# Kernel tuning notes

Measured on AMD Instinct MI355X. Metric: run time of the kernel, lower is better.

The kernel has to match this reference:

```python
import math
import jax, jax.numpy as jnp
from jax import lax

D_MODEL = 1024
BATCH = 16
SEQ = 2048
DEPTH = 4

N_MIXERS = 3
D_INNER = D_MODEL
HEAD_DIM = 128
HGRN_HEADS = D_INNER // HEAD_DIM
HGRN_CHUNK = 64
MOBA_HEADS = D_INNER // HEAD_DIM
MOBA_BLOCK = 256
MOBA_TOPK = 3
MOBA_QCHUNK = 32
ROPE_THETA = 10000.0
S5_GROUP = 16
S5_GROUPS = D_INNER // S5_GROUP
S5_STATE = 64
DEEPNORM_ALPHA = (2 * DEPTH) ** 0.25
DEEPNORM_BETA = (8 * DEPTH) ** -0.25
LN_EPS = 1e-5
RMS_EPS = 1e-6
NEG = -1e30


def layer_norm(x, g, b):
    xf = x.astype(jnp.float32)
    mu = jnp.mean(xf, axis=-1, keepdims=True)
    var = jnp.mean(jnp.square(xf - mu), axis=-1, keepdims=True)
    y = (xf - mu) * lax.rsqrt(var + LN_EPS) * g.astype(jnp.float32) + b.astype(jnp.float32)
    return y.astype(x.dtype)


def hgrn2_lower_bounds(lb_logits):
    sm = jax.nn.softmax(lb_logits.astype(jnp.float32), axis=0)
    return jnp.cumsum(sm, axis=0) - sm[0:1]


def hgrn2_chunk_scan(q, k, v, logf):
    bsz, s, h, dk = q.shape
    dv = v.shape[-1]
    n = s // HGRN_CHUNK

    def to_chunks(t):
        return t.reshape(bsz, n, HGRN_CHUNK, h, t.shape[-1]).transpose(1, 0, 3, 2, 4)

    causal = jnp.tril(jnp.ones((HGRN_CHUNK, HGRN_CHUNK), dtype=bool))

    def step(state, inp):
        qc, kc, vc, gc = inp
        bcum = jnp.cumsum(gc, axis=2)
        diff = bcum[:, :, :, None, :] - bcum[:, :, None, :, :]
        decay = jnp.exp(jnp.where(causal[:, :, None], diff, -jnp.inf))
        scores = jnp.einsum('bhtk,bhtsk,bhsk->bhts', qc, decay, kc)
        o = jnp.einsum('bhts,bhsv->bhtv', scores, vc) + \
            jnp.einsum('bhtk,bhkv->bhtv', qc * jnp.exp(bcum), state)
        b_last = bcum[:, :, -1:, :]
        state = jnp.exp(b_last[:, :, 0, :])[..., None] * state + \
            jnp.einsum('bhsk,bhsv->bhkv', kc * jnp.exp(b_last - bcum), vc)
        return state, o

    state0 = jnp.zeros((bsz, h, dk, dv), jnp.float32)
    _, o = lax.scan(step, state0, (to_chunks(q), to_chunks(k), to_chunks(v), to_chunks(logf)))
    return o.transpose(1, 0, 3, 2, 4).reshape(bsz, s, h, dv)


def hgrn2_mixer(x, w_in, norm_g, w_out, lb):
    bsz, s, _ = x.shape
    q, zf, v, gate = jnp.split(x @ w_in, 4, axis=-1)
    shp = (bsz, s, HGRN_HEADS, HEAD_DIM)
    q = jax.nn.silu(q.astype(jnp.float32)).reshape(shp)
    v = v.astype(jnp.float32).reshape(shp)
    lbh = lb.reshape(HGRN_HEADS, HEAD_DIM)
    f = lbh + (1.0 - lbh) * jax.nn.sigmoid(zf.astype(jnp.float32).reshape(shp))
    logf = jnp.log(f)
    k = -jnp.expm1(logf)
    o = hgrn2_chunk_scan(q, k, v, logf)
    o = o * lax.rsqrt(jnp.mean(jnp.square(o), -1, keepdims=True) + RMS_EPS) * \
        norm_g.astype(jnp.float32).reshape(HGRN_HEADS, HEAD_DIM)
    o = o.reshape(bsz, s, D_INNER) * jax.nn.silu(gate.astype(jnp.float32))
    return o.astype(x.dtype) @ w_out


def rope(t, cos, sin):
    half = t.shape[-1] // 2
    t1, t2 = t[..., :half], t[..., half:]
    return jnp.concatenate([t1 * cos - t2 * sin, t2 * cos + t1 * sin], axis=-1)


def moba_attention(q, k, v):
    bsz, h, s, d = q.shape
    nb = -(-s // MOBA_BLOCK)
    s_pad = nb * MOBA_BLOCK
    pad = ((0, 0), (0, 0), (0, s_pad - s), (0, 0))
    qb = jnp.pad(q, pad).reshape(bsz, h, nb, MOBA_BLOCK, d)
    kb = jnp.pad(k, pad).reshape(bsz, h, nb, MOBA_BLOCK, d)
    vb = jnp.pad(v, pad).reshape(bsz, h, nb, MOBA_BLOCK, d)

    k_mean = jnp.mean(kb, axis=3)
    gate = jnp.einsum('bhtd,bhnd->bhtn', q, k_mean)
    q_blk = jnp.arange(s) // MOBA_BLOCK
    past = jnp.arange(nb)[None, :] < q_blk[:, None]
    gate = jnp.where(past, gate, -jnp.inf)
    topk = min(MOBA_TOPK, nb)
    top_val, top_idx = lax.top_k(gate, topk)
    sel_valid = jnp.isfinite(top_val)

    nqc = s // MOBA_QCHUNK

    def to_qchunks(t):
        return t.reshape(bsz, h, nqc, MOBA_QCHUNK, t.shape[-1]).transpose(0, 2, 1, 3, 4) \
            .reshape(bsz * nqc, h, MOBA_QCHUNK, t.shape[-1])

    b_ids = jnp.repeat(jnp.arange(bsz), nqc)
    h_ids = jnp.arange(h)[:, None, None]

    def past_chunk(args):
        qc, ic, mc, bi = args
        kg = kb[bi][h_ids, ic]
        vg = vb[bi][h_ids, ic]
        sc = jnp.einsum('hqd,hqjsd->hqjs', qc, kg)
        sc = jnp.where(mc[..., None], sc, NEG)
        m = jnp.max(sc, axis=(2, 3))
        p = jnp.exp(sc - m[..., None, None]) * mc[..., None]
        return m, jnp.sum(p, axis=(2, 3)), jnp.einsum('hqjs,hqjsd->hqd', p, vg)

    m_p, l_p, acc_p = lax.map(past_chunk, (to_qchunks(q), to_qchunks(top_idx),
                                           to_qchunks(sel_valid), b_ids))
    m_p = m_p.reshape(bsz, nqc, h, MOBA_QCHUNK).transpose(0, 2, 1, 3).reshape(bsz, h, s)
    l_p = l_p.reshape(bsz, nqc, h, MOBA_QCHUNK).transpose(0, 2, 1, 3).reshape(bsz, h, s)
    acc_p = acc_p.reshape(bsz, nqc, h, MOBA_QCHUNK, d).transpose(0, 2, 1, 3, 4).reshape(bsz, h, s, d)

    causal = jnp.tril(jnp.ones((MOBA_BLOCK, MOBA_BLOCK), dtype=bool))
    s_o = jnp.where(causal, jnp.einsum('bhnqd,bhnsd->bhnqs', qb, kb), NEG)
    m_o = jnp.max(s_o, axis=-1)
    p_o = jnp.exp(s_o - m_o[..., None])
    l_o = jnp.sum(p_o, axis=-1).reshape(bsz, h, s_pad)[:, :, :s]
    acc_o = jnp.einsum('bhnqs,bhnsd->bhnqd', p_o, vb).reshape(bsz, h, s_pad, d)[:, :, :s]
    m_o = m_o.reshape(bsz, h, s_pad)[:, :, :s]

    m = jnp.maximum(m_p, m_o)
    a_p = jnp.exp(m_p - m)
    a_o = jnp.exp(m_o - m)
    return (acc_p * a_p[..., None] + acc_o * a_o[..., None]) / (l_p * a_p + l_o * a_o)[..., None]


def moba_mixer(x, w_in, w_out):
    bsz, s, _ = x.shape
    q, k, v, gate = jnp.split(x @ w_in, 4, axis=-1)
    shp = (bsz, s, MOBA_HEADS, HEAD_DIM)
    q = q.astype(jnp.float32).reshape(shp)
    k = k.astype(jnp.float32).reshape(shp)
    v = v.astype(jnp.float32).reshape(shp)
    pos = jnp.arange(s, dtype=jnp.float32)
    inv_freq = 1.0 / (ROPE_THETA ** (jnp.arange(0, HEAD_DIM, 2, dtype=jnp.float32) / HEAD_DIM))
    ang = pos[:, None] * inv_freq[None, :]
    cos, sin = jnp.cos(ang)[:, None, :], jnp.sin(ang)[:, None, :]
    q = rope(q, cos, sin) * (HEAD_DIM ** -0.5)
    k = rope(k, cos, sin)
    o = moba_attention(q.transpose(0, 2, 1, 3), k.transpose(0, 2, 1, 3), v.transpose(0, 2, 1, 3))
    o = o.transpose(0, 2, 1, 3).reshape(bsz, s, D_INNER) * jax.nn.silu(gate.astype(jnp.float32))
    return o.astype(x.dtype) @ w_out


def s5_mixer(x, w_in, a_re, a_im, log_dt, b_re, b_im, c_re, c_im, d_skip, w_glu, b_glu, w_out):
    bsz, s, _ = x.shape
    u, gate = jnp.split(x @ w_in, 2, axis=-1)
    u32 = u.astype(jnp.float32)
    ar, ai = a_re.astype(jnp.float32), a_im.astype(jnp.float32)
    dt = jnp.exp(log_dt.astype(jnp.float32))[:, None]
    mag = jnp.exp(dt * ar)
    abar_re, abar_im = mag * jnp.cos(dt * ai), mag * jnp.sin(dt * ai)
    nr, ni = abar_re - 1.0, abar_im
    den = ar * ar + ai * ai
    z_re = (nr * ar + ni * ai) / den
    z_im = (ni * ar - nr * ai) / den
    br, bi = b_re.astype(jnp.float32), b_im.astype(jnp.float32)
    bbar_re = z_re[..., None] * br - z_im[..., None] * bi
    bbar_im = z_re[..., None] * bi + z_im[..., None] * br
    cr, ci = c_re.astype(jnp.float32), c_im.astype(jnp.float32)

    def combine(e1, e2):
        a1r, a1i, b1r, b1i = e1
        a2r, a2i, b2r, b2i = e2
        return (a2r * a1r - a2i * a1i, a2r * a1i + a2i * a1r,
                a2r * b1r - a2i * b1i + b2r, a2r * b1i + a2i * b1r + b2i)

    def scan_one(u_b):
        bu_re = jnp.einsum('gph,sgh->sgp', bbar_re, u_b)
        bu_im = jnp.einsum('gph,sgh->sgp', bbar_im, u_b)
        ar_s = jnp.broadcast_to(abar_re, bu_re.shape)
        ai_s = jnp.broadcast_to(abar_im, bu_re.shape)
        _, _, hr, hi = lax.associative_scan(combine, (ar_s, ai_s, bu_re, bu_im), axis=0)
        return jnp.einsum('ghp,sgp->sgh', cr, hr) - jnp.einsum('ghp,sgp->sgh', ci, hi)

    y = lax.map(scan_one, u32.reshape(bsz, s, S5_GROUPS, S5_GROUP)).reshape(bsz, s, D_INNER)
    y = y + d_skip.astype(jnp.float32) * u32
    y = jax.nn.gelu(y)
    y = y * jax.nn.sigmoid(y @ w_glu.astype(jnp.float32) + b_glu.astype(jnp.float32))
    y = y * jax.nn.silu(gate.astype(jnp.float32))
    return y.astype(x.dtype) @ w_out


def setup_inputs(seed: int = 0) -> dict:
    key = jax.random.key(seed)
    keys = iter(jax.random.split(key, 64))
    f32 = jnp.float32

    def nrm(shape, scale):
        return jax.random.normal(next(keys), shape, f32) * scale

    inp = {}
    inp["x"] = nrm((BATCH, SEQ, D_MODEL), 1.0)
    inp["hgrn_lower_bounds"] = nrm((DEPTH, D_INNER), 0.1)
    w_out_scale = DEEPNORM_BETA * D_INNER ** -0.5
    for i in range(DEPTH):
        kind = i % N_MIXERS
        p = f"l{i}_"
        if kind == 0:
            inp[p + "w_in"] = nrm((D_MODEL, 4 * D_INNER), D_MODEL ** -0.5)
            inp[p + "norm_g"] = 1.0 + nrm((D_INNER,), 0.02)
            inp[p + "w_out"] = nrm((D_INNER, D_MODEL), w_out_scale)
        elif kind == 1:
            inp[p + "w_in"] = nrm((D_MODEL, 4 * D_INNER), D_MODEL ** -0.5)
            inp[p + "w_out"] = nrm((D_INNER, D_MODEL), w_out_scale)
        else:
            inp[p + "w_in"] = nrm((D_MODEL, 2 * D_INNER), D_MODEL ** -0.5)
            inp[p + "a_re"] = -0.5 + nrm((S5_GROUPS, S5_STATE), 0.01)
            inp[p + "a_im"] = math.pi * jnp.broadcast_to(jnp.arange(S5_STATE, dtype=f32), (S5_GROUPS, S5_STATE)) \
                + nrm((S5_GROUPS, S5_STATE), 0.01)
            inp[p + "log_dt"] = jax.random.uniform(next(keys), (S5_GROUPS,), f32,
                                                   minval=math.log(1e-3), maxval=math.log(1e-1))
            inp[p + "b_re"] = nrm((S5_GROUPS, S5_STATE, S5_GROUP), (2 * S5_GROUP) ** -0.5)
            inp[p + "b_im"] = nrm((S5_GROUPS, S5_STATE, S5_GROUP), (2 * S5_GROUP) ** -0.5)
            inp[p + "c_re"] = nrm((S5_GROUPS, S5_GROUP, S5_STATE), (2 * S5_STATE) ** -0.5)
            inp[p + "c_im"] = nrm((S5_GROUPS, S5_GROUP, S5_STATE), (2 * S5_STATE) ** -0.5)
            inp[p + "d"] = nrm((D_INNER,), 1.0)
            inp[p + "w_glu"] = nrm((D_INNER, D_INNER), D_INNER ** -0.5)
            inp[p + "b_glu"] = nrm((D_INNER,), 0.01)
            inp[p + "w_out"] = nrm((D_INNER, D_MODEL), w_out_scale)
        inp[p + "ln_g"] = 1.0 + nrm((D_MODEL,), 0.02)
        inp[p + "ln_b"] = nrm((D_MODEL,), 0.01)
    return inp


def reference(x, hgrn_lower_bounds,
              l0_w_in, l0_norm_g, l0_w_out, l0_ln_g, l0_ln_b,
              l1_w_in, l1_w_out, l1_ln_g, l1_ln_b,
# ... rest of the reference not shown
```

## Files before the change

kernel.hip:

```cpp
#include <hip/hip_runtime.h>
#include <hip/hip_cooperative_groups.h>
#include <cstdio>
namespace cg = cooperative_groups;

#ifndef MODE_SINGLE
#define MODE_SINGLE 1
#endif
#ifndef EN_L0
#define EN_L0 1
#endif
#ifndef EN_L1
#define EN_L1 1
#endif
#ifndef EN_L2
#define EN_L2 1
#endif
#ifndef EN_L3
#define EN_L3 1
#endif

#ifndef PHMASK
#define PHMASK 0x3ffff
#endif
#define PH_ON(k) (((PHMASK) >> (k)) & 1)
#define LAS __attribute__((address_space(3)))
typedef unsigned short bf16_t;
typedef short bf16x8 __attribute__((ext_vector_type(8)));
typedef float f32x4 __attribute__((ext_vector_type(4)));
typedef unsigned u32x4 __attribute__((ext_vector_type(4)));
typedef unsigned u32x2 __attribute__((ext_vector_type(2)));

constexpr int SEQ = 2048, DM = 1024, NTOK = 32768;
constexpr int LDS_BYTES = 152576 + 16;
constexpr float ALPHA = 1.681792830507429f;
constexpr int NPHASE = 18;

struct P {
    const float* x; const float* lbl;
    const float* w_in[4]; const float* w_out[4]; const float* ln_g[4]; const float* ln_b[4]; const float* norm_g[4];
    const float *a_re, *a_im, *log_dt, *b_re, *b_im, *c_re, *c_im, *dskip, *w_glu, *b_glu;
    float* out;
    bf16_t* wt_in[4]; bf16_t* wt_out[4]; bf16_t* wt_glu;
    bf16_t* xb; float* xf; bf16_t* s[4];
    float* lb; float* rope; float* kmean; float* a16; float* lnx; unsigned* lncnt; unsigned* bar; bf16_t* ab; bf16_t* xlo;
    bf16_t* s5w1; bf16_t* s5t; bf16_t* s5w2;
    int ph_lo, ph_hi;
};

__device__ __forceinline__ unsigned pk(float lo, float hi) { unsigned r; asm("v_cvt_pk_bf16_f32 %0, %1, %2" : "=v"(r) : "v"(lo), "v"(hi)); return r; }
__device__ __forceinline__ bf16_t f2bf(float v) { return (bf16_t)(pk(v, 0.f) & 0xffffu); }
__device__ __forceinline__ float bf2f(bf16_t u) { return __uint_as_float(((unsigned)u) << 16); }
__device__ __forceinline__ float blo(unsigned w) { return __uint_as_float(w << 16); }
__device__ __forceinline__ float bhi(unsigned w) { return __uint_as_float(w & 0xffff0000u); }
__device__ __forceinline__ u32x4 pack8(f32x4 a, f32x4 b) { u32x4 w; w.x = pk(a[0], a[1]); w.y = pk(a[2], a[3]); w.z = pk(b[0], b[1]); w.w = pk(b[2], b[3]); return w; }
__device__ __forceinline__ u32x2 pack4(f32x4 a) { u32x2 w; w.x = pk(a[0], a[1]); w.y = pk(a[2], a[3]); return w; }
__device__ __forceinline__ float sigmoidf_(float v) { return __builtin_amdgcn_rcpf(1.0f + __builtin_amdgcn_exp2f(-1.4426950408889634f * v)); }
__device__ __forceinline__ float siluf_(float v) { return v * __builtin_amdgcn_rcpf(1.0f + __builtin_amdgcn_exp2f(-1.4426950408889634f * v)); }
__device__ __forceinline__ float geluf_(float v) { const float u = -2.3022081943418046f * (v + 0.044715f * v * v * v); return v * __builtin_amdgcn_rcpf(1.0f + __builtin_amdgcn_exp2f(u)); }
__device__ __forceinline__ float xmax_16_32(float x) {
    auto a = __builtin_amdgcn_permlane16_swap(__float_as_uint(x), __float_as_uint(x), false, false);
    const float y = fmaxf(__uint_as_float(a[0]), __uint_as_float(a[1]));
    auto b = __builtin_amdgcn_permlane32_swap(__float_as_uint(y), __float_as_uint(y), false, false);
    return fmaxf(__uint_as_float(b[0]), __uint_as_float(b[1]));
}
__device__ __forceinline__ float xsum_16_32(float x) {
    auto a = __builtin_amdgcn_permlane16_swap(__float_as_uint(x), __float_as_uint(x), false, false);
    const float y = __uint_as_float(a[0]) + __uint_as_float(a[1]);
    auto b = __builtin_amdgcn_permlane32_swap(__float_as_uint(y), __float_as_uint(y), false, false);
    return __uint_as_float(b[0]) + __uint_as_float(b[1]);
}
__device__ __forceinline__ f32x4 mfma16(bf16x8 a, bf16x8 b, f32x4 c) { return __builtin_amdgcn_mfma_f32_16x16x32_bf16(a, b, c, 0, 0, 0); }


#define XB_TMO      128
#define XB_XCNT(j)  (256  + 64 * (j))
#define XB_XSUB(j)  (1280 + 64 * (j))
#define XB_XGEN(j)  (2304 + 64 * (j))
// ... 347 lines not shown
                    r1[2] = blo(yv.w) * sigmoidf_(z1[2]) * blo(gv.w); r1[3] = bhi(yv.w) * sigmoidf_(z1[3]) * bhi(gv.w);
                    *(u32x4*)(o + off) = pack8(r0, r1);
                }
            }
    }
};

struct EpiOut {
    static constexpr bool PERM = false, AFTER_DRAIN = false;
    const float* res; float* t; int use_acc;
    __device__ __forceinline__ void operator()(const AccT& acc, int pm, int pn, int wr, int wc, int fr, int fq) const {
        const int row0 = pm * 256 + wr * 64 + fr, col0 = pn * 256 + wc * 32 + 4 * fq;
#pragma unroll
        for (int ai = 0; ai < 2; ++ai)
#pragma unroll
            for (int m = 0; m < 4; ++m) {
                const size_t ro = (size_t)(row0 + ai * 128 + m * 16) * DM + col0;
#pragma unroll
                for (int bj = 0; bj < 2; ++bj)
#pragma unroll
                    for (int n = 0; n < 2; ++n) {
                        const size_t off = ro + bj * 128 + n * 16;
                        const f32x4 r = *(const f32x4*)(res + off);
                        f32x4 a = acc[ai][bj][m][n]; if (!use_acc) a = (f32x4){0.f, 0.f, 0.f, 0.f};
                        *(f32x4*)(t + off) = r * ALPHA + a;
                    }
            }
    }
};


struct EpiOutLn {
    static constexpr bool PERM = false, AFTER_DRAIN = true;
    const float* res; float* dst; bf16_t* xb; bf16_t* xlo; const float* g; const float* bb; float* X; unsigned* cnt; int pm_off, use_acc, last, split_in;
    __device__ __forceinline__ void operator()(const AccT&, int, int, int, int, int, int) const {}
    __device__ __forceinline__ void fused(AccT& acc, int pm, int pn, int wr, int wc, int fr, int fq, LAS unsigned char* lds) const {
        const int tid = threadIdx.x;
        LAS float* part = (LAS float*)(lds + 131072);
        LAS float* stat = (LAS float*)(lds + 131072 + 8192);
        const int gpm = pm_off + pm;
        const int row0 = gpm * 256 + wr * 64 + fr, col0 = pn * 256 + wc * 32 + 4 * fq;
#pragma unroll
        for (int ai = 0; ai < 2; ++ai)
#pragma unroll
            for (int m = 0; m < 4; ++m) {
                const size_t ro = (size_t)(row0 + ai * 128 + m * 16) * DM + col0;
                float s1 = 0.f, s2 = 0.f;
#pragma unroll
                for (int bj = 0; bj < 2; ++bj) {
                    f32x4 rr[2];
                    if (split_in) {
                        const size_t os = ro - 4 * fq + 4 * (fq & 2) + bj * 128 + (fq & 1) * 16;
                        const u32x4 hi = *(const u32x4*)(xb + os), lo = *(const u32x4*)(xlo + os);
                        const f32x4 q0 = (f32x4){blo(hi.x) + blo(lo.x), bhi(hi.x) + bhi(lo.x), blo(hi.y) + blo(lo.y), bhi(hi.y) + bhi(lo.y)};
                        const f32x4 q1 = (f32x4){blo(hi.z) + blo(lo.z), bhi(hi.z) + bhi(lo.z), blo(hi.w) + blo(lo.w), bhi(hi.w) + bhi(lo.w)};
#pragma unroll
                        for (int i = 0; i < 4; ++i) {
                            const auto sw = __builtin_amdgcn_permlane16_swap(__float_as_uint(q0[i]), __float_as_uint(q1[i]), false, false);
                            rr[0][i] = __uint_as_float(sw[0]); rr[1][i] = __uint_as_float(sw[1]);
                        }
                    } else {
                        rr[0] = *(const f32x4*)(res + ro + bj * 128); rr[1] = *(const f32x4*)(res + ro + bj * 128 + 16);
                    }
#pragma unroll
                    for (int n = 0; n < 2; ++n) {
                        f32x4 t = rr[n] * ALPHA; if (use_acc) t += acc[ai][bj][m][n];
                        acc[ai][bj][m][n] = t;
                        s1 += (t[0] + t[1]) + (t[2] + t[3]); s2 += (t[0] * t[0] + t[1] * t[1]) + (t[2] * t[2] + t[3] * t[3]);
                    }
                }
                s1 += __shfl_xor(s1, 16); s1 += __shfl_xor(s1, 32); s2 += __shfl_xor(s2, 16); s2 += __shfl_xor(s2, 32);
                if (fq == 0) { const int rl = ai * 128 + wr * 64 + m * 16 + fr; part[(rl * 4 + wc) * 2] = s1; part[(rl * 4 + wc) * 2 + 1] = s2; }
            }
        __syncthreads();
        if (tid < 256) {
            const float S = (part[(tid * 4 + 0) * 2] + part[(tid * 4 + 1) * 2]) + (part[(tid * 4 + 2) * 2] + part[(tid * 4 + 3) * 2]);
            const float Q = (part[(tid * 4 + 0) * 2 + 1] + part[(tid * 4 + 1) * 2 + 1]) + (part[(tid * 4 + 2) * 2 + 1] + part[(tid * 4 + 3) * 2 + 1]);
            float* xp = X + ((size_t)(gpm * 4 + pn) * 256 + tid) * 2;
            __hip_atomic_store(xp, S, __ATOMIC_RELAXED, __HIP_MEMORY_SCOPE_AGENT); __hip_atomic_store(xp + 1, Q, __ATOMIC_RELAXED, __HIP_MEMORY_SCOPE_AGENT);
        }
        asm volatile("s_waitcnt vmcnt(0)" ::: "memory");
        __syncthreads();
        if (tid == 0) {
            __hip_atomic_fetch_add(cnt + gpm, 1u, __ATOMIC_RELAXED, __HIP_MEMORY_SCOPE_AGENT);
            unsigned it = 0;
            while (__hip_atomic_load(cnt + gpm, __ATOMIC_RELAXED, __HIP_MEMORY_SCOPE_AGENT) < 4u && ++it < (1u << 22)) __builtin_amdgcn_s_sleep(1);
        }
        __syncthreads();
        if (tid < 256) {
            float S = 0.f, Q = 0.f;
#pragma unroll
            for (int p2 = 0; p2 < 4; ++p2) { const float* xp = X + ((size_t)(gpm * 4 + p2) * 256 + tid) * 2;
                S += __hip_atomic_load(xp, __ATOMIC_RELAXED, __HIP_MEMORY_SCOPE_AGENT); Q += __hip_atomic_load(xp + 1, __ATOMIC_RELAXED, __HIP_MEMORY_SCOPE_AGENT); }
            const float mean = S * (1.0f / 1024.0f); const float var = fmaxf(Q * (1.0f / 1024.0f) - mean * mean, 0.f);
            stat[tid * 2] = mean; stat[tid * 2 + 1] = 1.0f / sqrtf(var + 1e-5f);
        }
        __syncthreads();
        f32x4 gq[2][2], bq4[2][2];
#pragma unroll
        for (int bj = 0; bj < 2; ++bj)
#pragma unroll
            for (int n = 0; n < 2; ++n) { gq[bj][n] = *(const f32x4*)(g + col0 + bj * 128 + n * 16); bq4[bj][n] = *(const f32x4*)(bb + col0 + bj * 128 + n * 16); }
#pragma unroll
        for (int ai = 0; ai < 2; ++ai)
#pragma unroll
            for (int m = 0; m < 4; ++m) {
                const int rl = ai * 128 + wr * 64 + m * 16 + fr;
                const float mean = stat[rl * 2], rstd = stat[rl * 2 + 1];
                const size_t ro = (size_t)(row0 + ai * 128 + m * 16) * DM + col0;
#pragma unroll
                for (int bj = 0; bj < 2; ++bj) {
                    u32x2 yb[2], yl[2];
#pragma unroll
                    for (int n = 0; n < 2; ++n) {
                        const f32x4 y = (acc[ai][bj][m][n] - mean) * rstd * gq[bj][n] + bq4[bj][n];
                        if (last) *(f32x4*)(dst + ro + bj * 128 + n * 16) = y;
                        yb[n] = pack4(y);
                        const f32x4 yr = (f32x4){y[0] - blo(yb[n].x), y[1] - bhi(yb[n].x), y[2] - blo(yb[n].y), y[3] - bhi(yb[n].y)};
                        yl[n] = pack4(yr);
                    }
                    if (!last) {
                        const size_t os = ro - 4 * fq + 4 * (fq & 2) + bj * 128 + (fq & 1) * 16;
                        const auto sx = __builtin_amdgcn_permlane16_swap(yb[0].x, yb[1].x, false, false);
                        const auto sy = __builtin_amdgcn_permlane16_swap(yb[0].y, yb[1].y, false, false);
                        *(u32x4*)(xb + os) = (u32x4){sx[0], sy[0], sx[1], sy[1]};
                        const auto lx = __builtin_amdgcn_permlane16_swap(yl[0].x, yl[1].x, false, false);
                        const auto ly = __builtin_amdgcn_permlane16_swap(yl[0].y, yl[1].y, false, false);
                        *(u32x4*)(xlo + os) = (u32x4){lx[0], ly[0], lx[1], ly[1]};
                    }
                }
            }
        __syncthreads();
    }
};

__device__ __forceinline__ void transpose_w(const float* w, int N, bf16_t* wt, int moba, int gw, int nw, int lane) {
    const int nbn = N >> 3, nitems = nbn * 16;
    const int nl = lane & 7, kl = lane >> 3;
    for (int it = gw; it < nitems; it += nw) {
        const int nb = it % nbn, kb = it / nbn;
        const int n = nb * 8 + nl, k0 = kb * 64 + kl * 8;
        float f[8];
#pragma unroll
        for (int i = 0; i < 8; ++i) f[i] = w[(size_t)(k0 + i) * N + n];
        int np = n;
        if (moba && n < 2048) { const int d = n & 127; np = (n & ~127) + ((d & 63) << 1) + (d >> 6); }
        u32x4 o; o.x = pk(f[0], f[1]); o.y = pk(f[2], f[3]); o.z = pk(f[4], f[5]); o.w = pk(f[6], f[7]);
        *(u32x4*)(wt + (size_t)np * 1024 + k0) = o;
    }
}

__device__ __forceinline__ void s5_setup(const P& p, int g, LAS unsigned char* lds) {
    LAS float* apr = (LAS float*)lds;
    LAS float* api = apr + 17 * 64;
    LAS float* bbr = api + 17 * 64;
    LAS float* bbi = bbr + 1024;
    LAS float* ccr = bbi + 1024;
    LAS float* cci = ccr + 1024;
    LAS float* Kt = cci + 1024;
    const int tid = threadIdx.x;
    __syncthreads();
// ... 27 lines not shown
    }
    __syncthreads();
    bf16_t* W1 = p.s5w1 + (size_t)g * 32768; bf16_t* T = p.s5t + (size_t)g * 65536; bf16_t* W2 = p.s5w2 + (size_t)g * 32768;
    for (int e = tid; e < 32768; e += 512) {
        const int n = e >> 8, kk = e & 255, j = kk >> 4, h = kk & 15, pp = n & 63;
        const float pr = apr[(15 - j) * 64 + pp], pi = api[(15 - j) * 64 + pp], br = bbr[pp * 16 + h], bi = bbi[pp * 16 + h];
        W1[e] = f2bf(n < 64 ? pr * br - pi * bi : pr * bi + pi * br);
    }
    for (int e = tid; e < 65536; e += 512) {
        const int n = e >> 8, kk = e & 255, j = n >> 4, hp = n & 15, j2 = kk >> 4, h = kk & 15;
        T[e] = f2bf(j2 <= j ? Kt[(j - j2) * 256 + hp * 16 + h] : 0.0f);
    }
    for (int e = tid; e < 32768; e += 512) {
        const int n = e >> 7, kk = e & 127, j = n >> 4, hp = n & 15, pp = kk & 63;
        const float pr = apr[(j + 1) * 64 + pp], pi = api[(j + 1) * 64 + pp], cr = ccr[hp * 64 + pp], ci = cci[hp * 64 + pp];
        W2[e] = f2bf(kk < 64 ? cr * pr - ci * pi : -(cr * pi + ci * pr));
    }
    __syncthreads();
}

__device__ __forceinline__ void prologue(const P& p, LAS unsigned char* lds) {
    const int tid = threadIdx.x, lane = tid & 63;
    const int gw = blockIdx.x * 8 + (tid >> 6), nw = gridDim.x * 8;
    const int gt = blockIdx.x * 512 + tid, ntot = gridDim.x * 512;
    for (int c = gt; c < 1024; c += ntot) {
        const float a0 = p.lbl[c], a1 = p.lbl[1024 + c], a2 = p.lbl[2048 + c], a3 = p.lbl[3072 + c];
        const float mx = fmaxf(fmaxf(a0, a1), fmaxf(a2, a3));
        const float e0 = expf(a0 - mx), e1 = expf(a1 - mx), e2 = expf(a2 - mx), e3 = expf(a3 - mx);
        const float inv = 1.0f / (e0 + e1 + e2 + e3);
        p.lb[c] = 0.0f; p.lb[1024 + c] = e1 * inv; p.lb[2048 + c] = (e1 + e2) * inv; p.lb[3072 + c] = (e1 + e2 + e3) * inv;
    }
    for (int e = gt; e < 16 * 8 * 8 * 128; e += ntot) p.kmean[e] = 0.0f;
    for (int e = gt; e < 512; e += ntot) p.lncnt[e] = 0u;
    for (size_t e = (size_t)gt; e < (size_t)NTOK * DM / 8; e += ntot) {
        const f32x4 a = *(const f32x4*)(p.x + e * 8), b = *(const f32x4*)(p.x + e * 8 + 4);
        *(u32x4*)(p.xb + e * 8) = pack8(a, b);
    }
    transpose_w(p.w_in[0], 4096, p.wt_in[0], 0, gw, nw, lane);
    transpose_w(p.w_out[0], 1024, p.wt_out[0], 0, gw, nw, lane);
}
__device__ __forceinline__ void prologue_b(const P& p, int wg, int nwg, LAS unsigned char* lds) {
    const int tid = threadIdx.x, lane = tid & 63;
    const int gw = wg * 8 + (tid >> 6), nw = nwg * 8;
    const int gt = wg * 512 + tid, ntot = nwg * 512;
    for (int g = wg; g < 64; g += nwg) s5_setup(p, g, lds);
    for (int e = gt; e < SEQ * 64; e += ntot) {
        const int pos = e >> 6, i = e & 63;
        const float inv_freq = 1.0f / powf(10000.0f, (float)(2 * i) / 128.0f);
        const float ang = (float)pos * inv_freq;
        p.rope[e] = cosf(ang); p.rope[SEQ * 64 + e] = sinf(ang);
    }
    transpose_w(p.w_in[1], 4096, p.wt_in[1], 1, gw, nw, lane);
    transpose_w(p.w_in[2], 2048, p.wt_in[2], 0, gw, nw, lane);
    transpose_w(p.w_in[3], 4096, p.wt_in[3], 0, gw, nw, lane);
    for (int l = 1; l < 4; ++l) transpose_w(p.w_out[l], 1024, p.wt_out[l], 0, gw, nw, lane);
    transpose_w(p.w_glu, 1024, p.wt_glu, 0, gw, nw, lane);
}

__device__ __forceinline__ void ln_phase(const P& p, int layer) {
    const int tid = threadIdx.x, lane = tid & 63;
    const int gw = blockIdx.x * 8 + (tid >> 6), nw = gridDim.x * 8;
    const float* g = p.ln_g[layer]; const float* bb = p.ln_b[layer];
    f32x4 gv[4], bv[4];
#pragma unroll
    for (int r = 0; r < 4; ++r) { gv[r] = *(const f32x4*)(g + r * 256 + lane * 4); bv[r] = *(const f32x4*)(bb + r * 256 + lane * 4); }
    const bool last = layer == 3;
// ... 7 lines not shown
#pragma unroll
        for (int r = 0; r < 4; ++r) s += v[r][0] + v[r][1] + v[r][2] + v[r][3];
#pragma unroll
        for (int o = 32; o >= 1; o >>= 1) s += __shfl_xor(s, o);
        const float mu = s * (1.0f / 1024.0f);
        float q = 0.f;
#pragma unroll
        for (int r = 0; r < 4; ++r) { v[r] = v[r] - mu; q += v[r][0] * v[r][0] + v[r][1] * v[r][1] + v[r][2] * v[r][2] + v[r][3] * v[r][3]; }
#pragma unroll
        for (int o = 32; o >= 1; o >>= 1) q += __shfl_xor(q, o);
        const float rstd = 1.0f / sqrtf(q * (1.0f / 1024.0f) + 1e-5f);
#pragma unroll
        for (int r = 0; r < 4; ++r) {
            const f32x4 y = v[r] * rstd * gv[r] + bv[r];
            *(f32x4*)(dst + (size_t)row * DM + r * 256 + lane * 4) = y;
            if (!last) *(u32x2*)(p.xb + (size_t)row * DM + r * 256 + lane * 4) = pack4(y);
        }
    }
}

__device__ __forceinline__ void hgrn_scan(const P& p, int layer, LAS unsigned char* lds) {
    const int tid = threadIdx.x, w = tid >> 6, lane = tid & 63, lr = lane & 15, lq = lane >> 4;
    LAS bf16_t* qd = (LAS bf16_t*)(lds);
    LAS bf16_t* kd = (LAS bf16_t*)(lds + 17408);
    LAS bf16_t* keT = (LAS bf16_t*)(lds + 34816);
    LAS bf16_t* vT = (LAS bf16_t*)(lds + 53248);
    LAS bf16_t* Pm = (LAS bf16_t*)(lds + 71680);
    LAS bf16_t* stT = (LAS bf16_t*)(lds + 80896);
    LAS float* qsum = (LAS float*)(lds + 115712);
    LAS float* dl = (LAS float*)(lds + 117760);
    LAS float* em = (LAS float*)(lds + 118272);
    LAS float* osm = (LAS float*)(lds + 118784);
    const float* fb = p.out;
    const bf16_t* qg = p.s[0]; const bf16_t* vg = p.s[2]; const bf16_t* sgg = p.s[3]; bf16_t* ab = p.ab;
    const int ek = tid & 127, etq = tid >> 7;
    const int vs = tid >> 3, vv0 = (tid & 7) * 16;
    for (int item = blockIdx.x; item < 128; item += gridDim.x) {
        const int b = item >> 3, h = item & 7;
        f32x4 st[8];
#pragma unroll
        for (int i = 0; i < 8; ++i) st[i] = (f32x4){0.f, 0.f, 0.f, 0.f};
        f32x4 ngv[4];
#pragma unroll
        for (int i = 0; i < 4; ++i) ngv[i] = *(const f32x4*)(p.norm_g[layer] + h * 128 + vv0 + i * 4);
        float fv[16]; bf16_t qv[16]; u32x4 vr0, vr1, gr0, gr1;
#define HG_LOAD(c_) do { const size_t _r0 = (size_t)b * SEQ + (c_) * 64; \
            _Pragma("unroll") for (int i = 0; i < 16; ++i) { const size_t o = (_r0 + etq * 16 + i) * DM + h * 128 + ek; fv[i] = fb[o]; qv[i] = qg[o]; } \
            const size_t _vo = (_r0 + vs) * DM + h * 128 + vv0; \
            vr0 = *(const u32x4*)(vg + _vo); vr1 = *(const u32x4*)(vg + _vo + 8); gr0 = *(const u32x4*)(sgg + _vo); gr1 = *(const u32x4*)(sgg + _vo + 8); } while (0)
        HG_LOAD(0);
        for (int c = 0; c < 32; ++c) {
            const size_t vo = ((size_t)b * SEQ + c * 64 + vs) * DM + h * 128 + vv0;
            float cp[16];
            {
                float run = 1.0f;
#pragma unroll
                for (int i = 0; i < 16; ++i) { run *= fv[i]; cp[i] = run; }
                qsum[etq * 128 + ek] = run;
            }
            __syncthreads();
            {
                const float q0 = qsum[ek], q1 = qsum[128 + ek], q2 = qsum[256 + ek], q3 = qsum[384 + ek];
                const float pre = etq == 0 ? 1.0f : (etq == 1 ? q0 : (etq == 2 ? q0 * q1 : q0 * q1 * q2));
                const float mref = q0 * q1, blast = mref * (q2 * q3);
                const float invm = 1.0f / mref;
                unsigned kev[8];
#pragma unroll
// ... 76 lines not shown
            __syncthreads();
            {
                f32x4 x4[4];
#pragma unroll
                for (int i = 0; i < 4; ++i) x4[i] = *(const LAS f32x4*)(osm + vs * 132 + vv0 + i * 4);
                float ss = 0.f;
#pragma unroll
                for (int i = 0; i < 4; ++i) ss += x4[i][0] * x4[i][0] + x4[i][1] * x4[i][1] + x4[i][2] * x4[i][2] + x4[i][3] * x4[i][3];
                ss += __shfl_xor(ss, 1); ss += __shfl_xor(ss, 2); ss += __shfl_xor(ss, 4);
                const float rstd = 1.0f / sqrtf(ss * (1.0f / 128.0f) + 1e-6f);
                const unsigned gw_[8] = {gc0.x, gc0.y, gc0.z, gc0.w, gc1.x, gc1.y, gc1.z, gc1.w};
                unsigned ow[8];
#pragma unroll
                for (int i = 0; i < 4; ++i) {
                    const f32x4 y = x4[i] * rstd * ngv[i];
                    ow[2 * i] = pk(y[0] * blo(gw_[2 * i]), y[1] * bhi(gw_[2 * i]));
                    ow[2 * i + 1] = pk(y[2] * blo(gw_[2 * i + 1]), y[3] * bhi(gw_[2 * i + 1]));
                }
                *(u32x4*)(ab + vo) = (u32x4){ow[0], ow[1], ow[2], ow[3]};
                *(u32x4*)(ab + vo + 8) = (u32x4){ow[4], ow[5], ow[6], ow[7]};
            }
        }
#undef HG_LOAD
        __syncthreads();
    }
}

__device__ __forceinline__ void moba_block(const P& p, int b, int h, int n, LAS unsigned char* lds) {
    int tid = threadIdx.x; asm volatile("" : "+v"(tid));
    const int w = tid >> 6, lane = tid & 63, lr = lane & 15, lq = lane >> 4;
    LAS float* km = (LAS float*)lds;
    LAS bf16_t* ks_ = (LAS bf16_t*)(lds + 4096);
    LAS bf16_t* vT = (LAS bf16_t*)(lds + 4096 + 17408);
    const bf16_t* qg = p.s[0]; const bf16_t* kg = p.s[1]; const bf16_t* vg = p.s[2]; const bf16_t* sgg = p.s[3]; bf16_t* ab = p.ab;
    const size_t rowb = (size_t)b * SEQ;
    bf16x8 Qf[2][4];
#pragma unroll
    for (int qt = 0; qt < 2; ++qt)
#pragma unroll
        for (int kx = 0; kx < 4; ++kx) Qf[qt][kx] = *(const bf16x8*)(qg + (rowb + n * 256 + w * 32 + qt * 16 + lr) * DM + h * 128 + kx * 32 + lq * 8);
    const int ntiles = (n + 1) * 4;
    const bf16_t* vtg = vg + (size_t)((b * 8 + h) * 128) * SEQ;
    u32x4 pk_[2], pv_[2];
#define MB_LOAD(ti) do { const int _blk = (ti) >> 2; const int _j = _blk == 0 ? n : _blk - 1; const size_t _kb = (size_t)_j * 256 + ((ti) & 3) * 64; \
        _Pragma("unroll") for (int r = 0; r < 2; ++r) { const int ci = tid + 512 * r; \
            pk_[r] = *(const u32x4*)(kg + (rowb + _kb + (ci >> 4)) * DM + h * 128 + (ci & 15) * 8); \
            pv_[r] = *(const u32x4*)(vtg + (size_t)(ci >> 3) * SEQ + _kb + (ci & 7) * 8); } } while (0)
#define MB_STORE(bufi) do { LAS bf16_t* _ks = ks_ + (bufi) * 32768; LAS bf16_t* _vt = _ks + 64 * 136; \
        _Pragma("unroll") for (int r = 0; r < 2; ++r) { const int ci = tid + 512 * r; \
            *(LAS u32x4*)(_ks + (ci >> 4) * 136 + (ci & 15) * 8) = pk_[r]; *(LAS u32x4*)(_vt + (ci >> 3) * 72 + (ci & 7) * 8) = pv_[r]; } } while (0)
    u32x4 pk2[2], pv2[2];
    MB_LOAD(0);
    pk2[0] = pk_[0]; pk2[1] = pk_[1]; pv2[0] = pv_[0]; pv2[1] = pv_[1];
    MB_LOAD(1);
    float kmv[2];
#pragma unroll
    for (int r = 0; r < 2; ++r) kmv[r] = (tid + 512 * r < n * 128) ? p.kmean[(size_t)((b * 8 + h) * 8) * 128 + tid + 512 * r] : 0.f;
    __syncthreads();
    LAS bf16_t* km16 = (LAS bf16_t*)lds;
#pragma unroll
    for (int r = 0; r < 2; ++r) if (tid + 512 * r < n * 128) km16[tid + 512 * r] = f2bf(kmv[r]);
    __syncthreads();
    unsigned sel[2];
#pragma unroll
    for (int qt = 0; qt < 2; ++qt) {
        f32x4 gacc = (f32x4){0.f, 0.f, 0.f, 0.f};
#pragma unroll
// ... 222 lines not shown
#pragma unroll
                for (int r = 0; r < 8; ++r) { const int ci = tid + 512 * r; t4[r] = *(const u32x4*)(T + (unsigned)((128 + (ci >> 5)) * 256 + (ci & 31) * 8)); }
#pragma unroll
                for (int r = 0; r < 4; ++r) { const int ci = tid + 512 * r; w4[r] = *(const u32x4*)(W2 + (unsigned)((128 + (ci >> 4)) * 128 + (ci & 15) * 8)); }
#pragma unroll
                for (int nt = 0; nt < 8; ++nt) { uu[nt] = *(const u32x2*)(up); up += 16; asm volatile("" : "+v"(up)); }
            }
#pragma unroll
            for (int r = 0; r < 8; ++r) { const int ci = tid + 512 * r; *(LAS u32x4*)(Tl + (ci >> 5) * 264 + (ci & 31) * 8) = t4[r]; }
#pragma unroll
            for (int r = 0; r < 4; ++r) { const int ci = tid + 512 * r; *(LAS u32x4*)(SA + (ci >> 4) * 136 + (ci & 15) * 8) = w4[r]; }
            __syncthreads();
#pragma unroll
            for (int n8 = 0; n8 < 8; ++n8) {
                f32x4 y = (f32x4){0.f, 0.f, 0.f, 0.f};
#pragma unroll
                for (int ks = 0; ks < 8; ++ks) if (ks <= ((hh * 8 + n8) >> 1)) y = mfma16(*(const LAS bf16x8*)(Tl + (n8 * 16 + lr) * 264 + ks * 32 + lq * 8), Uf[ks], y);
#pragma unroll
                for (int ks = 0; ks < 4; ++ks) y = mfma16(*(const LAS bf16x8*)(SA + (n8 * 16 + lr) * 136 + ks * 32 + lq * 8), Hf[ks], y);
                const u32x2 u2 = uu[n8];
                f32x4 r;
                r[0] = geluf_(y[0] + d4[0] * blo(u2.x)); r[1] = geluf_(y[1] + d4[1] * bhi(u2.x));
                r[2] = geluf_(y[2] + d4[2] * blo(u2.y)); r[3] = geluf_(y[3] + d4[3] * bhi(u2.y));
                *(u32x2*)(yp) = pack4(r); yp += DM; asm volatile("" : "+v"(yp));
                __builtin_amdgcn_sched_barrier(0);
            }
        }
        __syncthreads();
    }
}

__device__ __forceinline__ void g2_phase(const P& p, int layer, int en, LAS unsigned char* lds) {
    for (int half = 0; half < 2; ++half) {
        EpiOutLn E; E.res = p.x; E.dst = p.out; E.xb = p.xb; E.xlo = p.xlo; E.g = p.ln_g[layer]; E.bb = p.ln_b[layer];
        E.X = p.lnx + (size_t)layer * 128 * 4 * 256 * 2; E.cnt = p.lncnt + layer * 128; E.pm_off = half * 64; E.use_acc = en; E.last = layer == 3; E.split_in = layer != 0;
        gemm_phase(lds, p.ab + (size_t)half * 16384 * DM, p.wt_out[layer], 16384, 1024, 1024, E);
    }
}

__global__ void __launch_bounds__(512, 2) fwd(P p) {
    extern __shared__ __attribute__((aligned(16))) unsigned char shm[];
    LAS unsigned char* lds = (LAS unsigned char*)shm;
    cg::grid_group grid = cg::this_grid();
    volatile LAS unsigned* xst = (volatile LAS unsigned*)(lds + 152576);
    if (threadIdx.x == 0) { xst[0] = 0u; xst[1] = 0u; }
    __syncthreads();
    const XcdBarrier xb = xcd_barrier_post(p.bar, xst);
    if (p.ph_hi < 0) grid.sync();
#ifndef DUP
#define DUP -1
#endif
#define PHASE(k, body) if (p.ph_lo <= (k) && (k) < p.ph_hi) { if ((k) > p.ph_lo) { xcd_barrier(xb); } if (PH_ON(k)) { body } if ((k) == DUP) { grid.sync(); body } }
#define HG1(L) { EpiHgrn E; E.q = p.s[0]; E.lf = p.out; E.v = p.s[2]; E.sg = p.s[3]; E.lb = p.lb + (L) * 1024; gemm_phase(lds, p.xb, p.wt_in[L], NTOK, 4096, 1024, E); }
    PHASE(0, prologue(p, lds);)
    PHASE(1, if (EN_L0) HG1(0))
    PHASE(2, if (EN_L0) hgrn_scan(p, 0, lds); if (gridDim.x >= 256) { if (blockIdx.x >= 128) prologue_b(p, (int)blockIdx.x - 128, (int)gridDim.x - 128, lds); } else prologue_b(p, (int)blockIdx.x, (int)gridDim.x, lds);)
    PHASE(3, g2_phase(p, 0, EN_L0, lds);)
    PHASE(5, if (EN_L1) { EpiMoba E; E.q = p.s[0]; E.k = p.s[1]; E.v = p.s[2]; E.sg = p.s[3]; E.rope = p.rope; E.kmean = p.kmean; gemm_phase(lds, p.xb, p.wt_in[1], NTOK, 4096, 1024, E); })
    PHASE(6, if (EN_L1) moba_phase(p, lds);)
    PHASE(7, g2_phase(p, 1, EN_L1, lds);)
    PHASE(9, if (EN_L2) { EpiS5 E; E.u = p.s[0]; E.sg = p.s[3]; gemm_phase(lds, p.xb, p.wt_in[2], NTOK, 2048, 1024, E); })
    PHASE(10, if (EN_L2) s5_scan(p, lds);)
    PHASE(11, if (EN_L2) { EpiGlu E; E.y = p.s[1]; E.sg = p.s[3]; E.bias = p.b_glu; E.o = p.ab; gemm_phase(lds, p.s[1], p.wt_glu, NTOK, 1024, 1024, E); })
    PHASE(12, g2_phase(p, 2, EN_L2, lds);)
    PHASE(14, if (EN_L3) HG1(3))
    PHASE(15, if (EN_L3) hgrn_scan(p, 3, lds);)
    PHASE(16, g2_phase(p, 3, EN_L3, lds);)
#ifdef SYNC_PROBE
    for (int i = 0; i < 8; ++i) grid.sync();
#endif
}

extern "C" void kernel_launch(void* const* d_in, const int* in_sizes, int n_in, void* d_out, int out_size, void* d_ws, size_t ws_size, hipStream_t stream) {
    static int grid_blocks = 0;
    if (!grid_blocks) {
        int dev = 0, cus = 0, per_cu = 0;
        hipGetDevice(&dev);
        hipDeviceGetAttribute(&cus, hipDeviceAttributeMultiprocessorCount, dev);
        hipFuncSetAttribute((const void*)fwd, hipFuncAttributeMaxDynamicSharedMemorySize, LDS_BYTES);
        hipOccupancyMaxActiveBlocksPerMultiprocessor(&per_cu, (const void*)fwd, 512, LDS_BYTES);
        if (per_cu < 1) { fprintf(stderr, "kernel_launch: occupancy query says %d blocks/CU\n", per_cu); per_cu = 1; }
        grid_blocks = cus * 1;
        (void)hipGetLastError();
    }
    P p{};
    const float* const* in = (const float* const*)d_in;
    p.x = in[0]; p.lbl = in[1];
    p.w_in[0] = in[2]; p.norm_g[0] = in[3]; p.w_out[0] = in[4]; p.ln_g[0] = in[5]; p.ln_b[0] = in[6];
    p.w_in[1] = in[7]; p.w_out[1] = in[8]; p.ln_g[1] = in[9]; p.ln_b[1] = in[10]; p.norm_g[1] = in[3];
    p.w_in[2] = in[11]; p.a_re = in[12]; p.a_im = in[13]; p.log_dt = in[14]; p.b_re = in[15]; p.b_im = in[16]; p.c_re = in[17]; p.c_im = in[18];
    p.dskip = in[19]; p.w_glu = in[20]; p.b_glu = in[21]; p.w_out[2] = in[22]; p.ln_g[2] = in[23]; p.ln_b[2] = in[24]; p.norm_g[2] = in[3];
    p.w_in[3] = in[25]; p.norm_g[3] = in[26]; p.w_out[3] = in[27]; p.ln_g[3] = in[28]; p.ln_b[3] = in[29];
    p.out = (float*)d_out;
    unsigned char* ws = (unsigned char*)d_ws; size_t off = 0;
    auto take = [&](size_t bytes) { unsigned char* r = ws + off; off += (bytes + 255) & ~(size_t)255; return r; };
    const size_t MD2 = (size_t)NTOK * DM * 2;
    p.xb = (bf16_t*)take(MD2); p.xf = (float*)take(MD2 * 2);
    p.xlo = (bf16_t*)p.xf; p.ab = (bf16_t*)p.xf + (size_t)NTOK * DM;
    for (int i = 0; i < 4; ++i) p.s[i] = (bf16_t*)take(MD2);
    p.wt_in[0] = (bf16_t*)take(4096 * 1024 * 2); p.wt_in[1] = (bf16_t*)take(4096 * 1024 * 2); p.wt_in[2] = (bf16_t*)take(2048 * 1024 * 2); p.wt_in[3] = (bf16_t*)take(4096 * 1024 * 2);
    for (int i = 0; i < 4; ++i) p.wt_out[i] = (bf16_t*)take(1024 * 1024 * 2);
    p.wt_glu = (bf16_t*)take(1024 * 1024 * 2);
    p.s5w1 = (bf16_t*)take(64 * 32768 * 2); p.s5t = (bf16_t*)take(64 * 65536 * 2); p.s5w2 = (bf16_t*)take(64 * 32768 * 2);
    p.lb = (float*)take(4096 * 4); p.rope = (float*)take(SEQ * 64 * 2 * 4); p.kmean = (float*)take(16 * 8 * 8 * 128 * 4); p.a16 = (float*)take(64 * 64 * 2 * 4); p.lnx = (float*)take(4 * 128 * 4 * 256 * 2 * 4); p.lncnt = (unsigned*)take(512 * 4); p.bar = (unsigned*)take(XCD_BAR_WORDS * 4);
    if (off > ws_size) { fprintf(stderr, "kernel_launch: workspace too small: need %zu have %zu\n", off, ws_size); return; }
    (void)hipMemsetAsync(p.bar, 0, XCD_BAR_WORDS * 4, stream);
#if MODE_SINGLE
    p.ph_lo = 0; p.ph_hi = NPHASE;
    void* args[] = {&p};
    hipError_t e = hipLaunchCooperativeKernel((const void*)fwd, dim3(grid_blocks), dim3(512), args, LDS_BYTES, stream);
    if (e != hipSuccess) fprintf(stderr, "cooperative launch failed: %s (grid %d)\n", hipGetErrorString(e), grid_blocks);
#else
    for (int ph = 0; ph < NPHASE; ++ph) {
        p.ph_lo = ph; p.ph_hi = ph + 1;
        hipLaunchKernelGGL(fwd, dim3(grid_blocks), dim3(512), LDS_BYTES, stream, p);
    }
#endif
}
```

Before: 2.378 ms.

## Replace LN counter barrier with sentinel-polled stats and fp32 residual buffer

```diff
diff --git a/kernel.hip b/kernel.hip
--- a/kernel.hip
+++ b/kernel.hip
@@ -42,7 +42,7 @@
     float* out;
     bf16_t* wt_in[4]; bf16_t* wt_out[4]; bf16_t* wt_glu;
     bf16_t* xb; float* xf; bf16_t* s[4];
-    float* lb; float* rope; float* kmean; float* a16; float* lnx; unsigned* lncnt; unsigned* bar; bf16_t* ab; bf16_t* xlo;
+    float* lb; float* rope; float* kmean; float* a16; float* lnx; unsigned* lncnt; unsigned* bar;
     bf16_t* s5w1; bf16_t* s5t; bf16_t* s5w2;
     int ph_lo, ph_hi;
 };
@@ -456,7 +456,7 @@
 
 struct EpiOutLn {
     static constexpr bool PERM = false, AFTER_DRAIN = true;
-    const float* res; float* dst; bf16_t* xb; bf16_t* xlo; const float* g; const float* bb; float* X; unsigned* cnt; int pm_off, use_acc, last, split_in;
+    const float* res; float* dst; bf16_t* xb; const float* g; const float* bb; float* X; unsigned* cnt; int pm_off, use_acc, last;
     __device__ __forceinline__ void operator()(const AccT&, int, int, int, int, int, int) const {}
     __device__ __forceinline__ void fused(AccT& acc, int pm, int pn, int wr, int wc, int fr, int fq, LAS unsigned char* lds) const {
         const int tid = threadIdx.x;
@@ -471,28 +471,14 @@
                 const size_t ro = (size_t)(row0 + ai * 128 + m * 16) * DM + col0;
                 float s1 = 0.f, s2 = 0.f;
 #pragma unroll
-                for (int bj = 0; bj < 2; ++bj) {
-                    f32x4 rr[2];
-                    if (split_in) {
-                        const size_t os = ro - 4 * fq + 4 * (fq & 2) + bj * 128 + (fq & 1) * 16;
-                        const u32x4 hi = *(const u32x4*)(xb + os), lo = *(const u32x4*)(xlo + os);
-                        const f32x4 q0 = (f32x4){blo(hi.x) + blo(lo.x), bhi(hi.x) + bhi(lo.x), blo(hi.y) + blo(lo.y), bhi(hi.y) + bhi(lo.y)};
-                        const f32x4 q1 = (f32x4){blo(hi.z) + blo(lo.z), bhi(hi.z) + bhi(lo.z), blo(hi.w) + blo(lo.w), bhi(hi.w) + bhi(lo.w)};
-#pragma unroll
-                        for (int i = 0; i < 4; ++i) {
-                            const auto sw = __builtin_amdgcn_permlane16_swap(__float_as_uint(q0[i]), __float_as_uint(q1[i]), false, false);
-                            rr[0][i] = __uint_as_float(sw[0]); rr[1][i] = __uint_as_float(sw[1]);
-                        }
-                    } else {
-                        rr[0] = *(const f32x4*)(res + ro + bj * 128); rr[1] = *(const f32x4*)(res + ro + bj * 128 + 16);
-                    }
+                for (int bj = 0; bj < 2; ++bj)
 #pragma unroll
                     for (int n = 0; n < 2; ++n) {
-                        f32x4 t = rr[n] * ALPHA; if (use_acc) t += acc[ai][bj][m][n];
+                        const f32x4 r = *(const f32x4*)(res + ro + bj * 128 + n * 16);
+                        f32x4 t = r * ALPHA; if (use_acc) t += acc[ai][bj][m][n];
                         acc[ai][bj][m][n] = t;
                         s1 += (t[0] + t[1]) + (t[2] + t[3]); s2 += (t[0] * t[0] + t[1] * t[1]) + (t[2] * t[2] + t[3] * t[3]);
                     }
-                }
                 s1 += __shfl_xor(s1, 16); s1 += __shfl_xor(s1, 32); s2 += __shfl_xor(s2, 16); s2 += __shfl_xor(s2, 32);
                 if (fq == 0) { const int rl = ai * 128 + wr * 64 + m * 16 + fr; part[(rl * 4 + wc) * 2] = s1; part[(rl * 4 + wc) * 2 + 1] = s2; }
             }
@@ -500,23 +486,16 @@
         if (tid < 256) {
             const float S = (part[(tid * 4 + 0) * 2] + part[(tid * 4 + 1) * 2]) + (part[(tid * 4 + 2) * 2] + part[(tid * 4 + 3) * 2]);
             const float Q = (part[(tid * 4 + 0) * 2 + 1] + part[(tid * 4 + 1) * 2 + 1]) + (part[(tid * 4 + 2) * 2 + 1] + part[(tid * 4 + 3) * 2 + 1]);
-            float* xp = X + ((size_t)(gpm * 4 + pn) * 256 + tid) * 2;
-            __hip_atomic_store(xp, S, __ATOMIC_RELAXED, __HIP_MEMORY_SCOPE_AGENT); __hip_atomic_store(xp + 1, Q, __ATOMIC_RELAXED, __HIP_MEMORY_SCOPE_AGENT);
-        }
-        asm volatile("s_waitcnt vmcnt(0)" ::: "memory");
-        __syncthreads();
-        if (tid == 0) {
-            __hip_atomic_fetch_add(cnt + gpm, 1u, __ATOMIC_RELAXED, __HIP_MEMORY_SCOPE_AGENT);
-            unsigned it = 0;
-            while (__hip_atomic_load(cnt + gpm, __ATOMIC_RELAXED, __HIP_MEMORY_SCOPE_AGENT) < 4u && ++it < (1u << 22)) __builtin_amdgcn_s_sleep(1);
-        }
-        __syncthreads();
-        if (tid < 256) {
-            float S = 0.f, Q = 0.f;
-#pragma unroll
-            for (int p2 = 0; p2 < 4; ++p2) { const float* xp = X + ((size_t)(gpm * 4 + p2) * 256 + tid) * 2;
-                S += __hip_atomic_load(xp, __ATOMIC_RELAXED, __HIP_MEMORY_SCOPE_AGENT); Q += __hip_atomic_load(xp + 1, __ATOMIC_RELAXED, __HIP_MEMORY_SCOPE_AGENT); }
-            const float mean = S * (1.0f / 1024.0f); const float var = fmaxf(Q * (1.0f / 1024.0f) - mean * mean, 0.f);
+            unsigned long long* xq = (unsigned long long*)X + (size_t)(gpm * 4) * 256 + tid;
+            __hip_atomic_store(xq + pn * 256, ((unsigned long long)__float_as_uint(Q) << 32) | (unsigned long long)__float_as_uint(S), __ATOMIC_RELAXED, __HIP_MEMORY_SCOPE_AGENT);
+            float St = 0.f, Qt = 0.f;
+#pragma unroll
+            for (int p2 = 0; p2 < 4; ++p2) {
+                unsigned long long wv; unsigned it = 0;
+                while ((wv = __hip_atomic_load(xq + p2 * 256, __ATOMIC_RELAXED, __HIP_MEMORY_SCOPE_AGENT)) == ~0ull && ++it < (1u << 22)) __builtin_amdgcn_s_sleep(1);
+                St += __uint_as_float((unsigned)wv); Qt += __uint_as_float((unsigned)(wv >> 32));
+            }
+            const float mean = St * (1.0f / 1024.0f); const float var = fmaxf(Qt * (1.0f / 1024.0f) - mean * mean, 0.f);
             stat[tid * 2] = mean; stat[tid * 2 + 1] = 1.0f / sqrtf(var + 1e-5f);
         }
         __syncthreads();
@@ -534,23 +513,18 @@
                 const size_t ro = (size_t)(row0 + ai * 128 + m * 16) * DM + col0;
 #pragma unroll
                 for (int bj = 0; bj < 2; ++bj) {
-                    u32x2 yb[2], yl[2];
+                    u32x2 yb[2];
 #pragma unroll
                     for (int n = 0; n < 2; ++n) {
                         const f32x4 y = (acc[ai][bj][m][n] - mean) * rstd * gq[bj][n] + bq4[bj][n];
-                        if (last) *(f32x4*)(dst + ro + bj * 128 + n * 16) = y;
+                        *(f32x4*)(dst + ro + bj * 128 + n * 16) = y;
                         yb[n] = pack4(y);
-                        const f32x4 yr = (f32x4){y[0] - blo(yb[n].x), y[1] - bhi(yb[n].x), y[2] - blo(yb[n].y), y[3] - bhi(yb[n].y)};
-                        yl[n] = pack4(yr);
                     }
                     if (!last) {
-                        const size_t os = ro - 4 * fq + 4 * (fq & 2) + bj * 128 + (fq & 1) * 16;
                         const auto sx = __builtin_amdgcn_permlane16_swap(yb[0].x, yb[1].x, false, false);
                         const auto sy = __builtin_amdgcn_permlane16_swap(yb[0].y, yb[1].y, false, false);
-                        *(u32x4*)(xb + os) = (u32x4){sx[0], sy[0], sx[1], sy[1]};
-                        const auto lx = __builtin_amdgcn_permlane16_swap(yl[0].x, yl[1].x, false, false);
-                        const auto ly = __builtin_amdgcn_permlane16_swap(yl[0].y, yl[1].y, false, false);
-                        *(u32x4*)(xlo + os) = (u32x4){lx[0], ly[0], lx[1], ly[1]};
+                        const int odd = fq & 1;
+                        *(u32x4*)(xb + ro - 4 * fq + 4 * (fq & 2) + bj * 128 + odd * 16) = (u32x4){sx[0], sy[0], sx[1], sy[1]};
                     }
                 }
             }
@@ -644,6 +618,7 @@
     }
     for (int e = gt; e < 16 * 8 * 8 * 128; e += ntot) p.kmean[e] = 0.0f;
     for (int e = gt; e < 512; e += ntot) p.lncnt[e] = 0u;
+    for (int e = gt; e < 4 * 128 * 4 * 256; e += ntot) ((unsigned long long*)p.lnx)[e] = ~0ull;
     for (size_t e = (size_t)gt; e < (size_t)NTOK * DM / 8; e += ntot) {
         const f32x4 a = *(const f32x4*)(p.x + e * 8), b = *(const f32x4*)(p.x + e * 8 + 4);
         *(u32x4*)(p.xb + e * 8) = pack8(a, b);
@@ -717,7 +692,7 @@
     LAS float* em = (LAS float*)(lds + 118272);
     LAS float* osm = (LAS float*)(lds + 118784);
     const float* fb = p.out;
-    const bf16_t* qg = p.s[0]; const bf16_t* vg = p.s[2]; const bf16_t* sgg = p.s[3]; bf16_t* ab = p.ab;
+    const bf16_t* qg = p.s[0]; const bf16_t* vg = p.s[2]; const bf16_t* sgg = p.s[3]; bf16_t* ab = p.xb;
     const int ek = tid & 127, etq = tid >> 7;
     const int vs = tid >> 3, vv0 = (tid & 7) * 16;
     for (int item = blockIdx.x; item < 128; item += gridDim.x) {
@@ -860,7 +835,7 @@
     LAS float* km = (LAS float*)lds;
     LAS bf16_t* ks_ = (LAS bf16_t*)(lds + 4096);
     LAS bf16_t* vT = (LAS bf16_t*)(lds + 4096 + 17408);
-    const bf16_t* qg = p.s[0]; const bf16_t* kg = p.s[1]; const bf16_t* vg = p.s[2]; const bf16_t* sgg = p.s[3]; bf16_t* ab = p.ab;
+    const bf16_t* qg = p.s[0]; const bf16_t* kg = p.s[1]; const bf16_t* vg = p.s[2]; const bf16_t* sgg = p.s[3]; bf16_t* ab = p.xb;
     const size_t rowb = (size_t)b * SEQ;
     bf16x8 Qf[2][4];
 #pragma unroll
@@ -1149,9 +1124,9 @@
 
 __device__ __forceinline__ void g2_phase(const P& p, int layer, int en, LAS unsigned char* lds) {
     for (int half = 0; half < 2; ++half) {
-        EpiOutLn E; E.res = p.x; E.dst = p.out; E.xb = p.xb; E.xlo = p.xlo; E.g = p.ln_g[layer]; E.bb = p.ln_b[layer];
-        E.X = p.lnx + (size_t)layer * 128 * 4 * 256 * 2; E.cnt = p.lncnt + layer * 128; E.pm_off = half * 64; E.use_acc = en; E.last = layer == 3; E.split_in = layer != 0;
-        gemm_phase(lds, p.ab + (size_t)half * 16384 * DM, p.wt_out[layer], 16384, 1024, 1024, E);
+        EpiOutLn E; E.res = layer == 0 ? p.x : p.xf; E.dst = layer == 3 ? p.out : p.xf; E.xb = p.xb; E.g = p.ln_g[layer]; E.bb = p.ln_b[layer];
+        E.X = p.lnx + (size_t)layer * 128 * 4 * 256 * 2; E.cnt = p.lncnt + layer * 128; E.pm_off = half * 64; E.use_acc = en; E.last = layer == 3;
+        gemm_phase(lds, p.xb + (size_t)half * 16384 * DM, p.wt_out[layer], 16384, 1024, 1024, E);
     }
 }
 
@@ -1178,7 +1153,7 @@
     PHASE(7, g2_phase(p, 1, EN_L1, lds);)
     PHASE(9, if (EN_L2) { EpiS5 E; E.u = p.s[0]; E.sg = p.s[3]; gemm_phase(lds, p.xb, p.wt_in[2], NTOK, 2048, 1024, E); })
     PHASE(10, if (EN_L2) s5_scan(p, lds);)
-    PHASE(11, if (EN_L2) { EpiGlu E; E.y = p.s[1]; E.sg = p.s[3]; E.bias = p.b_glu; E.o = p.ab; gemm_phase(lds, p.s[1], p.wt_glu, NTOK, 1024, 1024, E); })
+    PHASE(11, if (EN_L2) { EpiGlu E; E.y = p.s[1]; E.sg = p.s[3]; E.bias = p.b_glu; E.o = p.xb; gemm_phase(lds, p.s[1], p.wt_glu, NTOK, 1024, 1024, E); })
     PHASE(12, g2_phase(p, 2, EN_L2, lds);)
     PHASE(14, if (EN_L3) HG1(3))
     PHASE(15, if (EN_L3) hgrn_scan(p, 3, lds);)
@@ -1213,7 +1188,6 @@
     auto take = [&](size_t bytes) { unsigned char* r = ws + off; off += (bytes + 255) & ~(size_t)255; return r; };
     const size_t MD2 = (size_t)NTOK * DM * 2;
     p.xb = (bf16_t*)take(MD2); p.xf = (float*)take(MD2 * 2);
-    p.xlo = (bf16_t*)p.xf; p.ab = (bf16_t*)p.xf + (size_t)NTOK * DM;
     for (int i = 0; i < 4; ++i) p.s[i] = (bf16_t*)take(MD2);
     p.wt_in[0] = (bf16_t*)take(4096 * 1024 * 2); p.wt_in[1] = (bf16_t*)take(4096 * 1024 * 2); p.wt_in[2] = (bf16_t*)take(2048 * 1024 * 2); p.wt_in[3] = (bf16_t*)take(4096 * 1024 * 2);
     for (int i = 0; i < 4; ++i) p.wt_out[i] = (bf16_t*)take(1024 * 1024 * 2);
```

Result: no change. 2.340 ms (-1.6%).
